# Kernel optimization log

Measured on AMD Instinct MI355X. Metric: run time of the kernel, lower is better.

The kernel has to match this reference:

```python
import math
import jax, jax.numpy as jnp
from jax import lax
import numpy as np

D_MODEL = 1024
BATCH = 8
SEQ = 4096
DEPTH = 2
DEC_BATCH = 8
DEC_SEQ = 2048

GRID_W = 64
HEAD_DIM = 64
MIX_WIDTH = D_MODEL
Q_BLOCK = 128
NORM_EPS = 1e-6
A_HEADS = 4
A_KV_HEADS = 2
A_THETA = 10000.0
B_HEADS = 4
B_SUB = HEAD_DIM // 2
B_ROT = B_SUB // 4
PARTIAL_THETA = 500000.0
C_HEADS = 4
RET_THETA = 10000.0
RET_CHUNK = 128
D_HEADS = 4
W_LORA = 64
A_LORA = 64
G_LORA = 128
WKV_GN_EPS = 64e-5
D_FF = ((-(-8 * D_MODEL // 3) + 255) // 256) * 256

A_W = A_HEADS * HEAD_DIM
A_KV_W = A_KV_HEADS * HEAD_DIM
B_W = B_HEADS * HEAD_DIM
C_W = C_HEADS * HEAD_DIM
D_W = D_HEADS * HEAD_DIM
A_COLS = A_W + 2 * A_KV_W
B_COLS = 3 * B_W
C_COLS = 4 * C_W
D_SPLITS = (D_W, D_W, D_W, W_LORA, W_LORA, A_LORA, G_LORA)
D_COLS = 3 * D_W + 2 * W_LORA + A_LORA + G_LORA
IN_COLS = A_COLS + B_COLS + C_COLS + D_COLS
GROUP_OFFS = (A_COLS, A_COLS + B_COLS, A_COLS + B_COLS + C_COLS)


def _rms(x, gain, eps=NORM_EPS):
    xf = x.astype(jnp.float32)
    y = xf * lax.rsqrt(jnp.mean(xf * xf, axis=-1, keepdims=True) + eps)
    return (y * gain.astype(jnp.float32)).astype(x.dtype)


def _split(z, sizes):
    offs = [int(o) for o in np.cumsum(sizes)[:-1]]
    return jnp.split(z, offs, axis=-1)


def _angles(pos, rot_dim, theta):
    inv = theta ** (-jnp.arange(0, rot_dim, 2, dtype=jnp.float32) / rot_dim)
    return pos.astype(jnp.float32)[:, None] * inv[None, :]


def _rotate(x, ang):
    half = x.shape[-1] // 2
    x1, x2 = x[..., :half], x[..., half:]
    c = jnp.cos(ang)[None, :, None, :].astype(x.dtype)
    s = jnp.sin(ang)[None, :, None, :].astype(x.dtype)
    return jnp.concatenate([x1 * c - x2 * s, x2 * c + x1 * s], axis=-1)


def _mixer_gqa(z, q_gain, k_gain, row_idx, col_idx):
    bn, t, _ = z.shape
    q, k, v = _split(z, (A_W, A_KV_W, A_KV_W))
    q = _rms(q.reshape(bn, t, A_HEADS, HEAD_DIM), q_gain)
    k = _rms(k.reshape(bn, t, A_KV_HEADS, HEAD_DIM), k_gain)
    v = v.reshape(bn, t, A_KV_HEADS, HEAD_DIM)
    half = HEAD_DIM // 2
    ang_r = _angles(row_idx, half, A_THETA)
    ang_c = _angles(col_idx, half, A_THETA)

    def axial(x):
        return jnp.concatenate([_rotate(x[..., :half], ang_r), _rotate(x[..., half:], ang_c)], axis=-1)

    q, k = axial(q), axial(k)
    g = A_HEADS // A_KV_HEADS
    nb = t // Q_BLOCK
    qb = q.reshape(bn, nb, Q_BLOCK, A_KV_HEADS, g, HEAD_DIM).transpose(1, 0, 3, 4, 2, 5)
    kt = k.transpose(0, 2, 1, 3)
    vt = v.transpose(0, 2, 1, 3)
    scale = HEAD_DIM ** -0.5

    def block(qblk):
        s = jnp.einsum('bhgqd,bhkd->bhgqk', qblk, kt).astype(jnp.float32) * scale
        p = jax.nn.softmax(s, axis=-1).astype(vt.dtype)
        return jnp.einsum('bhgqk,bhkd->bhgqd', p, vt)

    o = lax.map(block, qb)
    return o.transpose(1, 0, 4, 2, 3, 5).reshape(bn, t, A_W)


def _mixer_diff(z, lam_params, subln_gain, pos, lam_init):
    bn, t, _ = z.shape
    q, k, v = _split(z, (B_W, B_W, B_W))
    q = q.reshape(bn, t, 2 * B_HEADS, B_SUB)
    k = k.reshape(bn, t, 2 * B_HEADS, B_SUB)
    v = v.reshape(bn, t, B_HEADS, HEAD_DIM)
    ang = _angles(pos, B_ROT, PARTIAL_THETA)

    def partial_rope(x):
        return jnp.concatenate([_rotate(x[..., :B_ROT], ang), x[..., B_ROT:]], axis=-1)

    q, k = partial_rope(q), partial_rope(k)
    lp = lam_params.astype(jnp.float32)
    lam = jnp.exp(jnp.sum(lp[0] * lp[1])) - jnp.exp(jnp.sum(lp[2] * lp[3])) + lam_init
    nb = t // Q_BLOCK
    qb = q.reshape(bn, nb, Q_BLOCK, 2 * B_HEADS, B_SUB).transpose(1, 0, 3, 2, 4)
    kt = k.transpose(0, 2, 1, 3)
    vt = v.transpose(0, 2, 1, 3)
    scale = B_SUB ** -0.5

    def block(qblk):
        s = jnp.einsum('bhqd,bhkd->bhqk', qblk, kt).astype(jnp.float32) * scale
        p = jax.nn.softmax(s, axis=-1)
        p = p.reshape(p.shape[0], B_HEADS, 2, p.shape[2], p.shape[3])
        a = p[:, :, 0] - lam * p[:, :, 1]
        return jnp.einsum('bhqk,bhkd->bhqd', a.astype(vt.dtype), vt)

    o = lax.map(block, qb)
    o = o.transpose(1, 0, 3, 2, 4).reshape(bn, t, B_HEADS, HEAD_DIM)
    o = _rms(o, subln_gain) * (1.0 - lam_init)
    return o.reshape(bn, t, B_W)


def _retention_dir(q, k, v, log_gamma):
    bn, h, t, d = q.shape
    c = RET_CHUNK
    n = t // c
    qc = q.reshape(bn, h, n, c, d)
    kc = k.reshape(bn, h, n, c, d)
    vc = v.reshape(bn, h, n, c, d)
    i = jnp.arange(c, dtype=jnp.float32)
    lg = log_gamma.astype(jnp.float32)[:, None]
    diff = i[:, None] - i[None, :]
    dmask = jnp.where(diff >= 0, jnp.exp(lg[:, :, None] * jnp.maximum(diff, 0.0)), 0.0)
    inner = jnp.einsum('bhnid,bhnjd->bhnij', qc, kc) * dmask[None, :, None].astype(q.dtype)
    o_inner = jnp.einsum('bhnij,bhnje->bhnie', inner, vc)
    k_dec = jnp.exp(lg * (c - 1 - i))
    kv = jnp.einsum('bhnjd,bhnje->bhnde', kc * k_dec[None, :, None, :, None].astype(q.dtype), vc)
    g_chunk = jnp.exp(log_gamma.astype(jnp.float32) * c)[None, :, None, None]

    def step(state, kv_c):
        return g_chunk * state + kv_c, state

    s0 = jnp.zeros((bn, h, d, d), jnp.float32)
    _, states = lax.scan(step, s0, kv.transpose(2, 0, 1, 3, 4).astype(jnp.float32))
    states = states.transpose(1, 2, 0, 3, 4).astype(q.dtype)
    q_dec = jnp.exp(lg * (i + 1.0))
    cross = jnp.einsum('bhnid,bhnde->bhnie', qc * q_dec[None, :, None, :, None].astype(q.dtype), states)
    return (o_inner + cross).reshape(bn, h, t, d)


def _mixer_retention(z, gn_gain, pos, lg_fwd, lg_bwd):
    bn, t, _ = z.shape
    q, k, v, g = _split(z, (C_W, C_W, C_W, C_W))
    ang = _angles(pos, HEAD_DIM, RET_THETA)
    q = _rotate(q.reshape(bn, t, C_HEADS, HEAD_DIM), ang).transpose(0, 2, 1, 3)
    k = (_rotate(k.reshape(bn, t, C_HEADS, HEAD_DIM), ang) * (HEAD_DIM ** -0.5)).transpose(0, 2, 1, 3)
    v = v.reshape(bn, t, C_HEADS, HEAD_DIM).transpose(0, 2, 1, 3)
    fwd = _retention_dir(q, k, v, lg_fwd)
    bwd = jnp.flip(_retention_dir(jnp.flip(q, 2), jnp.flip(k, 2), jnp.flip(v, 2), lg_bwd), 2)
    o = (fwd + bwd).transpose(0, 2, 1, 3)
    o = _rms(o, gn_gain.reshape(C_HEADS, HEAD_DIM))
    return o.reshape(bn, t, C_W) * jax.nn.silu(g)


def _wkv7(r, w, k, v, kk, b, reverse):
    bn, t, h, n = r.shape
    xs = (r.transpose(1, 0, 2, 3), w.transpose(1, 0, 2, 3), k.transpose(1, 0, 2, 3),
          v.transpose(1, 0, 2, 3), kk.transpose(1, 0, 2, 3), b.transpose(1, 0, 2, 3))

    def step(state, xs_t):
        r_t, w_t, k_t, v_t, kk_t, b_t = xs_t
        sa = jnp.einsum('bhvk,bhk->bhv', state, -kk_t)
        state = state * w_t[:, :, None, :] + sa[..., None] * b_t[:, :, None, :] + v_t[..., None] * k_t[:, :, None, :]
        return state, jnp.einsum('bhvk,bhk->bhv', state, r_t)

    _, y = lax.scan(step, jnp.zeros((bn, h, n, n), jnp.float32), xs, reverse=reverse)
    return y.transpose(1, 0, 2, 3)


def _mixer_rwkv7(z, mu_prev, mu_next, w0, w_up, a0, a_up, g_up, k_k, k_a, r_k, gn_w, gn_b):
    bn, t, _ = z.shape
    z_prev = jnp.pad(z[:, :-1], ((0, 0), (1, 0), (0, 0)))
    z_next = jnp.pad(z[:, 1:], ((0, 0), (0, 1), (0, 0)))
    u = z + mu_prev * (z_prev - z) + mu_next * (z_next - z)
    r, k, v, wdf, wdb, ad, gd = _split(u, D_SPLITS)
    f32 = jnp.float32

    def decay(wd, w0_d, w_up_d):
        w = -jax.nn.softplus(-(w0_d + jnp.tanh(wd) @ w_up_d).astype(f32)) - 0.5
        return jnp.exp(-jnp.exp(w)).reshape(bn, t, D_HEADS, HEAD_DIM)

    dec_f = decay(wdf, w0[0], w_up[0])
    dec_b = decay(wdb, w0[1], w_up[1])
    a = jax.nn.sigmoid((a0 + ad @ a_up).astype(f32)).reshape(bn, t, D_HEADS, HEAD_DIM)
    g = (jax.nn.sigmoid(gd) @ g_up).astype(f32)
    rh = r.astype(f32).reshape(bn, t, D_HEADS, HEAD_DIM)
    kh = k.astype(f32).reshape(bn, t, D_HEADS, HEAD_DIM)
    vh = v.astype(f32).reshape(bn, t, D_HEADS, HEAD_DIM)
    kk = kh * k_k.astype(f32).reshape(D_HEADS, HEAD_DIM)
    kk = kk / jnp.maximum(jnp.sqrt(jnp.sum(kk * kk, axis=-1, keepdims=True)), 1e-12)
    kh = kh * (1.0 + (a - 1.0) * k_a.astype(f32).reshape(D_HEADS, HEAD_DIM))
    b = kk * a
    y = _wkv7(rh, dec_f, kh, vh, kk, b, False) + _wkv7(rh, dec_b, kh, vh, kk, b, True)
    mean = jnp.mean(y, axis=-1, keepdims=True)
    var = jnp.mean((y - mean) ** 2, axis=-1, keepdims=True)
    yn = (y - mean) * lax.rsqrt(var + WKV_GN_EPS) * gn_w.astype(f32).reshape(D_HEADS, HEAD_DIM) \
        + gn_b.astype(f32).reshape(D_HEADS, HEAD_DIM)
    yn = yn + jnp.sum(rh * kh * r_k.astype(f32), axis=-1, keepdims=True) * vh
    return (yn.reshape(bn, t, D_W) * g).astype(z.dtype)


def _trunk(x, p):
    bn, t, _ = x.shape
    rows = t // GRID_W
    row_idx = jnp.repeat(jnp.arange(rows), GRID_W)
    col_idx = jnp.tile(jnp.arange(GRID_W), rows)
    pos = jnp.arange(t)
    lg_fwd = jnp.log1p(-jnp.exp2(-5.0 - jnp.arange(C_HEADS, dtype=jnp.float32)))
    lg_bwd = lg_fwd[::-1]
    for l in range(DEPTH):
        h = _rms(x, p['norm_mix_pre'][l])
        z = h @ p['w_in'][l]
        z_a, z_b, z_c, z_d = jnp.split(z, list(GROUP_OFFS), axis=-1)
        lam_init = 0.8 - 0.6 * math.exp(-0.3 * l)
        o_a = _mixer_gqa(z_a, p['a_q_gain'][l], p['a_k_gain'][l], row_idx, col_idx)
        o_b = _mixer_diff(z_b, p['b_lambda'][l], p['b_subln_gain'][l], pos, lam_init)
        o_c = _mixer_retention(z_c, p['c_gn_gain'][l], pos, lg_fwd, lg_bwd)
        o_d = _mixer_rwkv7(z_d, p['d_mu_prev'][l], p['d_mu_next'][l], p['d_w0'][l], p['d_w_up'][l],
                           p['d_a0'][l], p['d_a_up'][l], p['d_g_up'][l], p['d_k_k'][l], p['d_k_a'][l],
                           p['d_r_k'][l], p['d_gn_w'][l], p['d_gn_b'][l])
        mix = jnp.concatenate([o_a, o_b, o_c, o_d], axis=-1) @ p['w_out'][l]
        x = x + _rms(mix, p['norm_mix_post'][l])
        h = _rms(x, p['norm_ffn_pre'][l])
        f = (jax.nn.silu(h @ p['ffn_w_gate'][l]) * (h @ p['ffn_w_up'][l])) @ p['ffn_w_down'][l]
        x = x + _rms(f, p['norm_ffn_post'][l])
    return x


def setup_inputs(seed: int = 0) -> dict:
    key = jax.random.key(seed)
# ... rest of the reference not shown
```

## Files before the change

### kernel.hip

```cpp
#include <hip/hip_runtime.h>
#include <hip/hip_cooperative_groups.h>
#include <cstdio>
#include <cstdint>
namespace cg = cooperative_groups;

#define DI __device__ __forceinline__
typedef unsigned short bf16_t;
typedef short bf16x8 __attribute__((ext_vector_type(8)));
typedef float f32x2 __attribute__((ext_vector_type(2)));
typedef float f32x4 __attribute__((ext_vector_type(4)));
typedef float f32x16 __attribute__((ext_vector_type(16)));
typedef unsigned u32x2 __attribute__((ext_vector_type(2)));
typedef unsigned u32x4 __attribute__((ext_vector_type(4)));
typedef __bf16 bf16x2_t __attribute__((ext_vector_type(2)));

constexpr int M0 = 32768, MT = 49152, DM = 1024, NIN = 3392, NINP = 3584, DFF = 2816;
constexpr int A_Q = 0, A_K = 256, A_V = 384, B_Q = 512, B_K = 768, B_V = 1024, C_Q = 1280, C_K = 1536, C_V = 1792, C_G = 2048, D_0 = 2304;
constexpr int PITCH = 144;
constexpr size_t PLANE = (size_t)MT * 256;
constexpr int LDS_BYTES = 73728;
constexpr float LOG2E = 1.4426950408889634f;
constexpr float EPS = 1e-6f;

enum { I_XP = 0, I_XS, I_NMPRE, I_NMPOST, I_NFPRE, I_NFPOST, I_WIN, I_WOUT, I_AQG, I_AKG, I_BLAM, I_BSUB, I_CGN, I_DMUP, I_DMUN, I_DW0, I_DWUP,
// ... 641 lines not shown
      if (t + 1 < nt) AT_LSTORE((t + 1) & 1, 0);
      __syncthreads();
    }
  } else {
    AT_GLOAD(0, 0); AT_GLOAD(1, 1); AT_LSTORE(0, 0); __syncthreads();
#pragma unroll 1
    for (int t2 = 0; t2 < nt; t2 += 2) {
      if (t2 + 2 < nt) AT_GLOAD(t2 + 2, 0);
      body(lds, lds + 9216, t2);
      AT_LSTORE(1, 1);
      __syncthreads();
      if (t2 + 3 < nt) AT_GLOAD(t2 + 3, 1);
      body(lds + 18432, lds + 18432 + 9216, t2 + 1);
      if (t2 + 2 < nt) AT_LSTORE(0, 0);
      __syncthreads();
    }
  }
#undef AT_GLOAD
#undef AT_LSTORE
  f32x16 r[2];
  if (MODE == 0) {
    const float l = l_run[0] + __shfl_xor(l_run[0], 32); const float inv = 1.0f / l;
#pragma unroll
    for (int df = 0; df < 2; ++df) r[df] = o[0][df] * inv;
  } else if (MODE == 1) {
    const float* lp = p.in[I_BLAM] + layer * 128;
    float s01 = 0.f, s23 = 0.f;
    for (int i = 0; i < 32; ++i) { s01 += lp[i] * lp[32 + i]; s23 += lp[64 + i] * lp[96 + i]; }
    const float lam_init = 0.8f - 0.6f * expf(-0.3f * (float)layer);
    const float lam = expf(s01) - expf(s23) + lam_init;
    const float l0 = l_run[0] + __shfl_xor(l_run[0], 32), l1 = l_run[NMAP - 1] + __shfl_xor(l_run[NMAP - 1], 32);
    const float i0 = 1.0f / l0, i1 = lam / l1;
    float ss = 0.f;
#pragma unroll
    for (int df = 0; df < 2; ++df) { r[df] = o[0][df] * i0 - o[NMAP - 1][df] * i1;
#pragma unroll
      for (int i = 0; i < 16; ++i) ss += r[df][i] * r[df][i]; }
    ss += __shfl_xor(ss, 32);
    const float rs = rsqrtf(ss * (1.0f / 64.0f) + EPS) * (1.0f - lam_init);
    const float* sg = p.in[I_BSUB] + layer * 64;
#pragma unroll
    for (int df = 0; df < 2; ++df)
#pragma unroll
      for (int i = 0; i < 16; ++i) r[df][i] *= rs * sg[df * 32 + (i & 3) + 8 * (i >> 2) + 4 * h];
  } else {
    float ss = 0.f;
#pragma unroll
    for (int df = 0; df < 2; ++df)
#pragma unroll
      for (int i = 0; i < 16; ++i) ss += o[0][df][i] * o[0][df][i];
    ss += __shfl_xor(ss, 32);
    const float rs = rsqrtf(ss * (1.0f / 64.0f) + EPS);
    const float* gg = p.in[I_CGN] + layer * 256 + head * 64;
    const bf16_t* zg = p.z + (size_t)(row0 + qi) * NIN + C_G + head * 64;
#pragma unroll
    for (int df = 0; df < 2; ++df)
#pragma unroll
      for (int g = 0; g < 4; ++g) { const u32x2 gw = *(const u32x2*)(zg + df * 32 + 8 * g + 4 * h);
        const float gv[4] = {bflo(gw.x), bfhi(gw.x), bflo(gw.y), bfhi(gw.y)};
#pragma unroll
        for (int e = 0; e < 4; ++e) { const float x = gv[e]; r[df][4 * g + e] = o[0][df][4 * g + e] * rs * gg[df * 32 + 8 * g + 4 * h + e] * (x / (1.0f + __expf(-x))); } }
  }
#pragma unroll
  for (int df = 0; df < 2; ++df)
#pragma unroll
    for (int g = 0; g < 4; ++g) { u32x2 v; v.x = pk(r[df][4 * g], r[df][4 * g + 1]); v.y = pk(r[df][4 * g + 2], r[df][4 * g + 3]); *(u32x2*)(zq + df * 32 + 8 * g + 4 * h) = v; }
}

template <class Epi>
DI void gemm_tile2(char* lds, const ASrc& A, const bf16_t* __restrict__ Bt, int K, int m0, int n0, const Epi& epi) {
  const int tid = opaque(threadIdx.x), lane = tid & 63, w = __builtin_amdgcn_readfirstlane(tid >> 6), wr = w >> 1, wc = w & 1, l31 = lane & 31, h = lane >> 5;
  const int nk = K >> 5, smask = (1 << A.shift) - 1;
  LASP char* ldsl = (LASP char*)lds;
  f32x16 acc[2][4];
#pragma unroll
  for (int a = 0; a < 2; ++a)
#pragma unroll
    for (int b = 0; b < 4; ++b)
#pragma unroll
      for (int i = 0; i < 16; ++i) acc[a][b][i] = 0.f;
  const int lrow = lane >> 2, lslot = lane & 3;
  int goffA[2], goffB[4];
#pragma unroll
  for (int i = 0; i < 2; ++i) { const int r = (2 * w + i) * 16 + lrow, c = lslot ^ ((r >> 2) & 3); goffA[i] = (r << 2) | c; }
#pragma unroll
  for (int i = 0; i < 4; ++i) { const int r = (4 * w + i) * 16 + lrow, c = lslot ^ ((r >> 2) & 3); goffB[i] = r * K + c * 8; }
#define G2_ISSUE(kt, st) do { const int k0_ = (kt) << 5, seg_ = k0_ >> A.shift, kk_ = k0_ & smask; \
    const bf16_t* bp_ = seg_ == 0 ? A.b0 : seg_ == 1 ? A.b1 : seg_ == 2 ? A.b2 : A.b3; const int st_ = seg_ == 0 ? A.s0 : seg_ == 1 ? A.s1 : seg_ == 2 ? A.s2 : A.s3; \
    _Pragma("unroll") for (int i_ = 0; i_ < 2; ++i_) { \
      const bf16_t* ga_ = bp_ + (size_t)(m0 + (goffA[i_] >> 2)) * st_ + kk_ + (goffA[i_] & 3) * 8; \
      __builtin_amdgcn_global_load_lds((const unsigned*)ga_, (LASP unsigned*)(ldsl + (st) * 24576 + (2 * w + i_) * 1024), 16, 0, 0); } \
    _Pragma("unroll") for (int i_ = 0; i_ < 4; ++i_) { \
      const bf16_t* gb_ = Bt + (size_t)n0 * K + goffB[i_] + k0_; \
      __builtin_amdgcn_global_load_lds((const unsigned*)gb_, (LASP unsigned*)(ldsl + (st) * 24576 + 8192 + (4 * w + i_) * 1024), 16, 0, 0); } } while (0)
  const int xr = (l31 >> 2) & 3;
  int coff[2];
#pragma unroll
  for (int s = 0; s < 2; ++s) coff[s] = ((2 * s + h) ^ xr) * 16;
#define G2_COMPUTE(st) do { const char* as = lds + (st) * 24576; const char* bs = as + 8192; \
    bf16x8 af[2][2], wf[2][4]; \
    _Pragma("unroll") for (int s = 0; s < 2; ++s) { \
      _Pragma("unroll") for (int mf = 0; mf < 2; ++mf) af[s][mf] = *(const bf16x8*)(as + (wr * 64 + mf * 32 + l31) * 64 + coff[s]); \
      _Pragma("unroll") for (int nf = 0; nf < 4; ++nf) wf[s][nf] = *(const bf16x8*)(bs + (wc * 128 + nf * 32 + l31) * 64 + coff[s]); } \
    __builtin_amdgcn_sched_barrier(0); __builtin_amdgcn_s_setprio(1); \
    _Pragma("unroll") for (int s = 0; s < 2; ++s) \
      _Pragma("unroll") for (int mf = 0; mf < 2; ++mf) _Pragma("unroll") for (int nf = 0; nf < 4; ++nf) acc[mf][nf] = MFMA32(wf[s][nf], af[s][mf], acc[mf][nf]); \
    __builtin_amdgcn_s_setprio(0); __builtin_amdgcn_sched_barrier(0); } while (0)
  G2_ISSUE(0, 0);
  for (int kt = 0; kt < nk; kt += 2) {
    asm volatile("s_waitcnt vmcnt(0)" ::: "memory"); __syncthreads();
    G2_ISSUE(kt + 1, 1);
    G2_COMPUTE(0);
    asm volatile("s_waitcnt vmcnt(0)" ::: "memory"); __syncthreads();
    if (kt + 2 < nk) G2_ISSUE(kt + 2, 0);
    G2_COMPUTE(1);
  }
  __syncthreads();
#pragma unroll
  for (int hf = 0; hf < 2; ++hf) {
    f32x16 t[2][2];
#pragma unroll
    for (int mf = 0; mf < 2; ++mf) { t[mf][0] = acc[mf][2 * hf]; t[mf][1] = acc[mf][2 * hf + 1]; }
    epi(t, m0 + wr * 64, n0 + wc * 128 + hf * 64, n0, wc, l31, h);
  }
  __syncthreads();
#undef G2_ISSUE
#undef G2_COMPUTE
}

template <class Epi>
DI void gemm_phase2(char* lds, const ASrc& A, const bf16_t* Bt, int K, int ntn, const Epi& epi) {
  const int xcd = blockIdx.x & 7, j = blockIdx.x >> 3, nloc = gridDim.x >> 3, per = 48 * ntn, grp = 8 * ntn;
  for (int li = j; li < per; li += nloc) {
    const int sg = li / grp, wi = li - sg * grp, nt = wi >> 3, mt = xcd * 48 + sg * 8 + (wi & 7);
    gemm_tile2(lds, A, Bt, K, mt * 128, nt * 256, epi);
  }
}

template <int MODE>
DI void attn3_item(char* lds, const Params& p, int layer, int seq, int head, int qt) {
  const int tid = opaque(threadIdx.x), lane = tid & 63, w = tid >> 6, l31 = lane & 31, h = lane >> 5;
  layer = opaque_s(layer); seq = opaque_s(seq); head = opaque_s(head); qt = opaque_s(qt);
  int row0, T; seq_info(seq, row0, T);
  const int QC = (MODE == 0 ? A_Q : C_Q) + head * 64;
  const int KC = MODE == 0 ? A_K + (head >> 1) * 64 : C_K + head * 64;
  const int VC = MODE == 0 ? A_V + (head >> 1) * 64 : C_V + head * 64;
  const int qw0 = qt * 256 + w * 64;
  bf16x8 qf[2][4];
#pragma unroll
  for (int qi = 0; qi < 2; ++qi)
#pragma unroll
    for (int s = 0; s < 4; ++s) qf[qi][s] = *(const bf16x8*)(p.z + (size_t)(row0 + qw0 + qi * 32 + l31) * NIN + QC + s * 16 + h * 8);
  const int srow = tid >> 3, sc8 = tid & 7;
  const bf16_t* kbase = p.z + (size_t)(row0 + srow) * NIN + KC + sc8 * 8;
  const bf16_t* vbase = p.z + (size_t)(row0 + srow) * NIN + VC + sc8 * 8;
  u32x4 rk[2], rv[2];
  const int nt = T >> 6;
  const int prow = (l31 & 19) | ((l31 & 4) << 1) | ((l31 & 8) >> 1);
#define A3_GLOAD(t) do { _Pragma("unroll") for (int i_ = 0; i_ < 2; ++i_) { const size_t off_ = (size_t)((t) * 64 + 32 * i_) * NIN; rk[i_] = *(const u32x4*)(kbase + off_); rv[i_] = *(const u32x4*)(vbase + off_); } } while (0)
#define A3_LSTORE(buf) do { char* ks_ = lds + (buf) * 18432; char* vs_ = ks_ + 9216; \
    _Pragma("unroll") for (int i_ = 0; i_ < 2; ++i_) { *(u32x4*)(ks_ + (srow + 32 * i_) * PITCH + sc8 * 16) = rk[i_]; *(u32x4*)(vs_ + (srow + 32 * i_) * PITCH + sc8 * 16) = rv[i_]; } } while (0)
  f32x16 o[2][2];
  float m_run[2], l_run[2];
#pragma unroll
  for (int a = 0; a < 2; ++a) { m_run[a] = -INFINITY; l_run[a] = 0.f;
#pragma unroll
    for (int b = 0; b < 2; ++b)
#pragma unroll
      for (int i = 0; i < 16; ++i) o[a][b][i] = 0.f; }
  float lf = 0.f, lb = 0.f;
  if (MODE == 2) { lf = log2f(1.0f - exp2f(-5.0f - (float)head)); lb = log2f(1.0f - exp2f(-5.0f - (float)(3 - head))); }
  A3_GLOAD(0); A3_LSTORE(0); __syncthreads();
#pragma unroll 1
  for (int t = 0; t < nt; ++t) {
    if (t + 1 < nt) A3_GLOAD(t + 1);
    const char* ks = lds + (t & 1) * 18432; const char* vs = ks + 9216;
    f32x16 st[2][2];
#pragma unroll
    for (int kf = 0; kf < 2; ++kf) {
#pragma unroll
      for (int qi = 0; qi < 2; ++qi)
#pragma unroll
        for (int i = 0; i < 16; ++i) st[qi][kf][i] = 0.f;
#pragma unroll
      for (int s = 0; s < 4; ++s) { const bf16x8 kfr = *(const bf16x8*)(ks + (kf * 32 + prow) * PITCH + s * 32 + h * 16);
#pragma unroll
        for (int qi = 0; qi < 2; ++qi) st[qi][kf] = MFMA32(kfr, qf[qi][s], st[qi][kf]); }
    }
    __builtin_amdgcn_sched_barrier(0);
#pragma unroll
    for (int qi = 0; qi < 2; ++qi) {
      bf16x8 pf[4];
      if (MODE == 2) {
        const int k0 = t * 64, qb = qw0 + qi * 32;
        const float dbase = (float)(qb + l31 - k0 - 8 * h);
        if (k0 + 63 < qb) {
#pragma unroll
          for (int kf = 0; kf < 2; ++kf)
#pragma unroll
            for (int i = 0; i < 16; ++i) { const float cc = (float)(32 * kf + (i & 3) + 4 * ((i >> 2) & 1) + 16 * ((i >> 3) & 1)); st[qi][kf][i] *= fexp2(lf * (dbase - cc)); }
        } else if (k0 > qb + 31) {
#pragma unroll
          for (int kf = 0; kf < 2; ++kf)
#pragma unroll
            for (int i = 0; i < 16; ++i) { const float cc = (float)(32 * kf + (i & 3) + 4 * ((i >> 2) & 1) + 16 * ((i >> 3) & 1)); st[qi][kf][i] *= fexp2(lb * (cc - dbase)); }
        } else {
#pragma unroll
          for (int kf = 0; kf < 2; ++kf)
#pragma unroll
            for (int i = 0; i < 16; ++i) { const float cc = (float)(32 * kf + (i & 3) + 4 * ((i >> 2) & 1) + 16 * ((i >> 3) & 1)); const float d = dbase - cc;
              float dd = fexp2(fminf(lf * d, -lb * d)); if (d == 0.f) dd = 2.0f; st[qi][kf][i] *= dd; }
        }
      } else {
        float mx = st[qi][0][0];
#pragma unroll
        for (int kf = 0; kf < 2; ++kf)
#pragma unroll
          for (int i = 0; i < 16; ++i) mx = fmaxf(mx, st[qi][kf][i]);
        mx = fmaxf(mx, __shfl_xor(mx, 32));
        const float mn = fmaxf(m_run[qi], mx); const float alpha = fexp2(m_run[qi] - mn); m_run[qi] = mn;
        float ps = 0.f;
#pragma unroll
        for (int kf = 0; kf < 2; ++kf)
#pragma unroll
          for (int i = 0; i < 16; ++i) { st[qi][kf][i] = fexp2(st[qi][kf][i] - mn); ps += st[qi][kf][i]; }
        l_run[qi] = l_run[qi] * alpha + ps;
#pragma unroll
        for (int df = 0; df < 2; ++df) o[qi][df] *= alpha;
      }
#pragma unroll
      for (int kf = 0; kf < 2; ++kf)
#pragma unroll
        for (int s2 = 0; s2 < 2; ++s2) { u32x4 u; u.x = pk(st[qi][kf][8 * s2], st[qi][kf][8 * s2 + 1]); u.y = pk(st[qi][kf][8 * s2 + 2], st[qi][kf][8 * s2 + 3]);
          u.z = pk(st[qi][kf][8 * s2 + 4], st[qi][kf][8 * s2 + 5]); u.w = pk(st[qi][kf][8 * s2 + 6], st[qi][kf][8 * s2 + 7]); pf[kf * 2 + s2] = __builtin_bit_cast(bf16x8, u); }
#pragma unroll
      for (int df = 0; df < 2; ++df)
#pragma unroll
        for (int ksx = 0; ksx < 4; ++ksx) { const bf16x8 vfr = *(const bf16x8*)(vs + (df * 32 + l31) * PITCH + ksx * 32 + h * 16); o[qi][df] = MFMA32(vfr, pf[ksx], o[qi][df]); }
      __builtin_amdgcn_sched_barrier(0);
    }
    __builtin_amdgcn_sched_barrier(0);
    if (t + 1 < nt) A3_LSTORE((t + 1) & 1);
    __syncthreads();
  }
#undef A3_GLOAD
#undef A3_LSTORE
#pragma unroll
  for (int qi = 0; qi < 2; ++qi) {
    const int qrow = row0 + qw0 + qi * 32 + l31;
    bf16_t* zq = p.z + (size_t)qrow * NIN + QC;
    f32x16 r[2];
    if (MODE == 0) {
      const float l = l_run[qi] + __shfl_xor(l_run[qi], 32); const float inv = 1.0f / l;
#pragma unroll
      for (int df = 0; df < 2; ++df) r[df] = o[qi][df] * inv;
    } else {
      float ss = 0.f;
#pragma unroll
      for (int df = 0; df < 2; ++df)
#pragma unroll
        for (int i = 0; i < 16; ++i) ss += o[qi][df][i] * o[qi][df][i];
      ss += __shfl_xor(ss, 32);
      const float rs = rsqrtf(ss * (1.0f / 64.0f) + EPS);
      const float* gg = p.in[I_CGN] + layer * 256 + head * 64;
      const bf16_t* zg = p.z + (size_t)qrow * NIN + C_G + head * 64;
#pragma unroll
      for (int df = 0; df < 2; ++df)
#pragma unroll
        for (int g = 0; g < 4; ++g) { const u32x2 gw = *(const u32x2*)(zg + df * 32 + 8 * g + 4 * h);
          const float gv[4] = {bflo(gw.x), bfhi(gw.x), bflo(gw.y), bfhi(gw.y)};
#pragma unroll
          for (int e = 0; e < 4; ++e) { const float x = gv[e]; r[df][4 * g + e] = o[qi][df][4 * g + e] * rs * gg[df * 32 + 8 * g + 4 * h + e] * (x / (1.0f + __expf(-x))); } }
    }
#pragma unroll
    for (int df = 0; df < 2; ++df)
#pragma unroll
      for (int g = 0; g < 4; ++g) { u32x2 v; v.x = pk(r[df][4 * g], r[df][4 * g + 1]); v.y = pk(r[df][4 * g + 2], r[df][4 * g + 3]); *(u32x2*)(zq + df * 32 + 8 * g + 4 * h) = v; }
  }
}

DI void ctr_barrier(unsigned* cnt) {
  asm volatile("s_waitcnt vmcnt(0) lgkmcnt(0)" ::: "memory");
  __syncthreads();
  if (threadIdx.x == 0) {
    __builtin_amdgcn_fence(__ATOMIC_RELEASE, "agent");
    asm volatile("s_waitcnt vmcnt(0)" ::: "memory");
    const unsigned G = gridDim.x;
    const unsigned old = __hip_atomic_fetch_add(cnt, 1u, __ATOMIC_RELAXED, __HIP_MEMORY_SCOPE_AGENT);
    const unsigned gen = old / G + 1u;
    if (old + 1u == gen * G) __hip_atomic_store(cnt + 64, gen, __ATOMIC_RELAXED, __HIP_MEMORY_SCOPE_AGENT);
    else while (__hip_atomic_load(cnt + 64, __ATOMIC_RELAXED, __HIP_MEMORY_SCOPE_AGENT) < gen) __builtin_amdgcn_s_sleep(1);
    __builtin_amdgcn_fence(__ATOMIC_ACQUIRE, "agent");
    asm volatile("s_waitcnt vmcnt(0)" ::: "memory");
  }
  __syncthreads();
}

DI int next_item(int* ctr, int* sh) {
  __syncthreads();
  if (threadIdx.x == 0) *sh = atomicAdd(ctr, 1);
  __syncthreads();
  return *sh;
}

__global__ void __launch_bounds__(256, 2) fwd(Params p) {
  extern __shared__ __attribute__((aligned(16))) char lds[];
  __shared__ int s_item;
  cg::grid_group grid = cg::this_grid();
  const int bid = blockIdx.x, nb = gridDim.x, tid = threadIdx.x, lane = tid & 63, w = tid >> 6;
  if (bid == 0) p.ctr[tid] = 0;
  for (int i = bid * 256 + tid; i < 4096 * 32; i += nb * 256) { const int t = i >> 5, j = i & 31; const float inv = powf(10000.0f, -(float)(2 * j) / 64.0f); float sn, cs; sincosf((float)t * inv, &sn, &cs); p.tabC[i] = (f32x2){cs, sn}; }
  for (int i = bid * 256 + tid; i < 4096 * 4; i += nb * 256) { const int t = i >> 2, j = i & 3; const float inv = powf(500000.0f, -(float)(2 * j) / 8.0f); float sn, cs; sincosf((float)t * inv, &sn, &cs); p.tabB[i] = (f32x2){cs, sn}; }
  for (int i = bid * 256 + tid; i < 64 * 16; i += nb * 256) { const int t = i >> 4, j = i & 15; const float inv = powf(10000.0f, -(float)(2 * j) / 32.0f); float sn, cs; sincosf((float)t * inv, &sn, &cs); p.tabA[i] = (f32x2){cs, sn}; }
  for (int l = 0; l < 2; ++l) {
    for (int i = bid * 256 + tid; i < (NINP - NIN) * 1024; i += nb * 256) p.wtin[(size_t)l * NINP * 1024 + (size_t)NIN * 1024 + i] = 0;
    for (int tl = bid; tl < 16 * 53; tl += nb) conv_T(lds, p.in[I_WIN] + (size_t)l * 1024 * NIN, 1024, NIN, p.wtin + (size_t)l * NINP * 1024, 0, tl);
    for (int tl = bid; tl < 16 * 16; tl += nb) conv_T(lds, p.in[I_WOUT] + (size_t)l * 1024 * 1024, 1024, 1024, p.wtout + (size_t)l * 1024 * 1024, 0, tl);
  }
  bf16_t* hb = p.pl;
  for (int row = bid * 4 + opaque(w); row < MT; row += nb * 8) {
    const int rb = row + nb * 4;
    const float* xin = row < M0 ? p.in[I_XP] + (size_t)row * 1024 : p.in[I_XS] + (size_t)(row - M0) * 1024;
    if (rb < MT) { const float* xinb = rb < M0 ? p.in[I_XP] + (size_t)rb * 1024 : p.in[I_XS] + (size_t)(rb - M0) * 1024;
      row_phase2(xin, xinb, p.out + (size_t)row * 1024, p.out + (size_t)rb * 1024, nullptr, nullptr, nullptr, p.in[I_NMPRE], hb + (size_t)row * 1024, hb + (size_t)rb * 1024, lane); }
    else row_phase(xin, p.out + (size_t)row * 1024, nullptr, nullptr, p.in[I_NMPRE], hb + (size_t)row * 1024, lane);
  }
  grid.sync();
  for (int l = 0; l < 2; ++l) {
    { ASrc A; A.b0 = hb; A.b1 = hb; A.b2 = hb; A.b3 = hb; A.s0 = A.s1 = A.s2 = A.s3 = 1024; A.shift = 12;
      EpiIn e; e.z = p.z; e.lds = lds; e.qg = p.in[I_AQG] + l * 64; e.kg = p.in[I_AKG] + l * 64; e.tabA = p.tabA; e.tabB = p.tabB; e.tabC = p.tabC;
      gemm_phase2(lds, A, p.wtin + (size_t)l * NINP * 1024, 1024, 14, e); }
    ctr_barrier((unsigned*)p.ctr + 96);
    for (int it = bid; it < MT / DTOK; it += nb) dprep_item(lds, p, l, it);
    ctr_barrier((unsigned*)p.ctr + 96);
    for (;;) {
      const int it = next_item(p.ctr + l * 16, &s_item);
      if (it >= 256 + 2048 + 1024) break;
      if (it < 256) { const int i2 = it >> 1; const int sq = i2 < 64 ? (i2 >> 3) : 8 + ((i2 - 64) >> 3); rwkv_item(lds, p, sq, (i2 >> 1) & 3, i2 & 1, it & 1); }
      else {
        int j = it - 256;
        if (j < 2048) {
          if (j < 1024) attn_item<1>(lds, p, l, j >> 7, (j >> 5) & 3, j & 31);
          else { const int r = (j - 1024) & 511; if (j < 1536) attn3_item<2>(lds, p, l, r >> 6, (r >> 4) & 3, r & 15); else attn3_item<0>(lds, p, l, r >> 6, (r >> 4) & 3, r & 15); }
        } else { j -= 2048;
          if (j < 512) attn_item<1>(lds, p, l, 8 + (j >> 6), (j >> 4) & 3, j & 15);
          else { const int r = (j - 512) & 255; if (j < 768) attn3_item<2>(lds, p, l, 8 + (r >> 5), (r >> 3) & 3, r & 7); else attn3_item<0>(lds, p, l, 8 + (r >> 5), (r >> 3) & 3, r & 7); }
        }
      }
    }
    ctr_barrier((unsigned*)p.ctr + 96);
    bf16_t* wtgu = p.pl + 5 * PLANE; bf16_t* wtd = wtgu + (size_t)2 * DFF * 1024;
    for (int it = bid; it < MT / DTOK + 3 * 704; it += nb) {
      if (it < MT / DTOK) dpost_item(lds, p, l, it);
      else { const int j = it - MT / DTOK;
        if (j < 704) conv_T(lds, p.in[I_FG] + (size_t)l * 1024 * DFF, 1024, DFF, wtgu, 1, j);
        else if (j < 1408) conv_T(lds, p.in[I_FU] + (size_t)l * 1024 * DFF, 1024, DFF, wtgu, 2, j - 704);
        else conv_T(lds, p.in[I_FD] + (size_t)l * DFF * 1024, DFF, 1024, wtd, 0, j - 1408); }
    }
    ctr_barrier((unsigned*)p.ctr + 96);
    { ASrc A; A.b0 = p.z + A_Q; A.b1 = p.z + B_Q; A.b2 = p.z + C_Q; A.b3 = p.pl + 4 * PLANE; A.s0 = A.s1 = A.s2 = NIN; A.s3 = 256; A.shift = 8;
      EpiStore e; e.out = hb; e.ldc = 1024; e.nmax = 1024;
      gemm_phase2(lds, A, p.wtout + (size_t)l * 1024 * 1024, 1024, 4, e); }
    ctr_barrier((unsigned*)p.ctr + 96);
    for (int row = bid * 4 + opaque(w); row < MT; row += nb * 8) { const int rb = row + nb * 4;
      if (rb < MT) row_phase2(p.out + (size_t)row * 1024, p.out + (size_t)rb * 1024, p.out + (size_t)row * 1024, p.out + (size_t)rb * 1024, hb + (size_t)row * 1024, hb + (size_t)rb * 1024,
                              p.in[I_NMPOST] + l * 1024, p.in[I_NFPRE] + l * 1024, hb + (size_t)row * 1024, hb + (size_t)rb * 1024, lane);
      else row_phase(p.out + (size_t)row * 1024, p.out + (size_t)row * 1024, hb + (size_t)row * 1024, p.in[I_NMPOST] + l * 1024, p.in[I_NFPRE] + l * 1024, hb + (size_t)row * 1024, lane); }
    ctr_barrier((unsigned*)p.ctr + 96);
    { ASrc A; A.b0 = hb; A.b1 = hb; A.b2 = hb; A.b3 = hb; A.s0 = A.s1 = A.s2 = A.s3 = 1024; A.shift = 12;
      EpiSwiGLU e; e.out = p.z;
      gemm_phase2(lds, A, wtgu, 1024, 22, e); }
    ctr_barrier((unsigned*)p.ctr + 96);
    { ASrc A; A.b0 = p.z; A.b1 = p.z; A.b2 = p.z; A.b3 = p.z; A.s0 = A.s1 = A.s2 = A.s3 = DFF; A.shift = 12;
      EpiStore e; e.out = hb; e.ldc = 1024; e.nmax = 1024;
      gemm_phase2(lds, A, wtd, DFF, 4, e); }
    ctr_barrier((unsigned*)p.ctr + 96);
    for (int row = bid * 4 + opaque(w); row < MT; row += nb * 8) { const int rb = row + nb * 4; const float* gp2 = l == 0 ? p.in[I_NMPRE] + 1024 : nullptr;
      if (rb < MT) row_phase2(p.out + (size_t)row * 1024, p.out + (size_t)rb * 1024, p.out + (size_t)row * 1024, p.out + (size_t)rb * 1024, hb + (size_t)row * 1024, hb + (size_t)rb * 1024,
                              p.in[I_NFPOST] + l * 1024, gp2, hb + (size_t)row * 1024, hb + (size_t)rb * 1024, lane);
      else row_phase(p.out + (size_t)row * 1024, p.out + (size_t)row * 1024, hb + (size_t)row * 1024, p.in[I_NFPOST] + l * 1024, gp2, hb + (size_t)row * 1024, lane); }
    if (l == 0) ctr_barrier((unsigned*)p.ctr + 96);
  }
}

extern "C" void kernel_launch(void* const* d_in, const int* in_sizes, int n_in, void* d_out, int out_size,
                              void* d_ws, size_t ws_size, hipStream_t stream) {
  static int grid_blocks = 0;
  if (!grid_blocks) {
    int dev = 0, cus = 0, per_cu = 0;
    hipGetDevice(&dev);
    hipDeviceGetAttribute(&cus, hipDeviceAttributeMultiprocessorCount, dev);
    hipFuncSetAttribute((const void*)fwd, hipFuncAttributeMaxDynamicSharedMemorySize, LDS_BYTES);
    hipOccupancyMaxActiveBlocksPerMultiprocessor(&per_cu, fwd, 256, LDS_BYTES);
    if (per_cu > 2) per_cu = 2;
    if (per_cu < 1) per_cu = 1;
    grid_blocks = cus * per_cu;
  }
  Params p{};
  for (int i = 0; i < 28; ++i) p.in[i] = (const float*)d_in[i];
  p.out = (float*)d_out;
  char* ws = (char*)d_ws;
  size_t off = 0;
  p.z = (bf16_t*)(ws + off); off += (size_t)MT * NIN * 2;
  p.pl = (bf16_t*)(ws + off); off += 7 * PLANE * 2;
  p.wtin = (bf16_t*)(ws + off); off += (size_t)2 * NINP * 1024 * 2;
  p.wtout = (bf16_t*)(ws + off); off += (size_t)2 * 1024 * 1024 * 2;
  p.tabC = (f32x2*)(ws + off); off += (size_t)4096 * 32 * 8;
  p.tabB = (f32x2*)(ws + off); off += (size_t)4096 * 4 * 8;
  p.tabA = (f32x2*)(ws + off); off += (size_t)64 * 16 * 8;
  p.ctr = (int*)(ws + off); off += 1024;
  if (off > ws_size) fprintf(stderr, "workspace too small: need %zu have %zu\n", off, ws_size);
  void* args[] = {&p};
  hipError_t e = hipLaunchCooperativeKernel((void*)fwd, dim3(grid_blocks), dim3(256), args, LDS_BYTES, stream);
  if (e != hipSuccess) fprintf(stderr, "coop launch failed: %s (grid %d)\n", hipGetErrorString(e), grid_blocks);
}
```

Baseline: 8.078 ms.

## Partition work queue by batch index across eight per-XCD counters

Replaces the single global atomic work counter for the attention/retention/RWKV phase with eight per-batch queues. Each block starts at the queue matching blockIdx&7, so its items mostly come from one batch index, and it steals from other queues when its own is empty. The aim is to keep each batch's K/V data resident in one XCD's L2 and to reduce contention on a single atomic. In exchange, item ordering within a batch changes (RWKV items first, then attention), which could hurt load balancing of the long RWKV items near the end. It also relies on the counters ctr+l*16..+7 being zeroed.

```diff
diff --git a/kernel.hip b/kernel.hip
--- a/kernel.hip
+++ b/kernel.hip
@@ -967,6 +967,18 @@
   __syncthreads();
   return *sh;
 }
+constexpr int XQ_N = 416;
+DI int next_item_x(int* ctr8, int* sh) {
+  __syncthreads();
+  if (threadIdx.x == 0) {
+    int r = -1;
+    const int x0 = blockIdx.x & 7;
+    for (int k = 0; k < 8; ++k) { const int x = (x0 + k) & 7; const int i = atomicAdd(ctr8 + x, 1); if (i < XQ_N) { r = (x << 16) | i; break; } }
+    *sh = r;
+  }
+  __syncthreads();
+  return *sh;
+}
 
 __global__ void __launch_bounds__(256, 2) fwd(Params p) {
   extern __shared__ __attribute__((aligned(16))) char lds[];
@@ -999,18 +1011,17 @@
     for (int it = bid; it < MT / DTOK; it += nb) dprep_item(lds, p, l, it);
     ctr_barrier((unsigned*)p.ctr + 96);
     for (;;) {
-      const int it = next_item(p.ctr + l * 16, &s_item);
-      if (it >= 256 + 2048 + 1024) break;
-      if (it < 256) { const int i2 = it >> 1; const int sq = i2 < 64 ? (i2 >> 3) : 8 + ((i2 - 64) >> 3); rwkv_item(lds, p, sq, (i2 >> 1) & 3, i2 & 1, it & 1); }
-      else {
-        int j = it - 256;
-        if (j < 2048) {
-          if (j < 1024) attn_item<1>(lds, p, l, j >> 7, (j >> 5) & 3, j & 31);
-          else { const int r = (j - 1024) & 511; if (j < 1536) attn3_item<2>(lds, p, l, r >> 6, (r >> 4) & 3, r & 15); else attn3_item<0>(lds, p, l, r >> 6, (r >> 4) & 3, r & 15); }
-        } else { j -= 2048;
-          if (j < 512) attn_item<1>(lds, p, l, 8 + (j >> 6), (j >> 4) & 3, j & 15);
-          else { const int r = (j - 512) & 255; if (j < 768) attn3_item<2>(lds, p, l, 8 + (r >> 5), (r >> 3) & 3, r & 7); else attn3_item<0>(lds, p, l, 8 + (r >> 5), (r >> 3) & 3, r & 7); }
-        }
+      const int it = next_item_x(p.ctr + l * 16, &s_item);
+      if (it < 0) break;
+      const int x = it >> 16; int i = it & 0xffff;
+      if (i < 32) { const int j = i & 15; rwkv_item(lds, p, i < 16 ? x : 8 + x, (j >> 2) & 3, (j >> 1) & 1, j & 1); }
+      else { i -= 32;
+        if (i < 128) attn_item<1>(lds, p, l, x, i >> 5, i & 31);
+        else if (i < 192) { i -= 128; attn3_item<2>(lds, p, l, x, i >> 4, i & 15); }
+        else if (i < 256) { i -= 192; attn3_item<0>(lds, p, l, x, i >> 4, i & 15); }
+        else if (i < 320) { i -= 256; attn_item<1>(lds, p, l, 8 + x, i >> 4, i & 15); }
+        else if (i < 352) { i -= 320; attn3_item<2>(lds, p, l, 8 + x, i >> 3, i & 7); }
+        else { i -= 352; attn3_item<0>(lds, p, l, 8 + x, i >> 3, i & 7); }
       }
     }
     ctr_barrier((unsigned*)p.ctr + 96);
```

New measurement: 8.043 ms. About the same (-0.4%).
